# Kernel optimization log

Hardware: AMD Instinct MI355X
Metric: run time of the kernel (lower is better)

## Reference

```python
import jax
import jax.numpy as jnp
from jax import lax
import numpy as np

D_MODEL = 1024
BATCH = 4
SEQ = 8192
DEPTH = 4

CTX_LEN = 256
GRID_W = 64
HEAD_DIM = 64
NA_HEADS = 8
NA_WIDTH = NA_HEADS * HEAD_DIM
NA_KH = 8
NA_KW = 16
LRU_WIDTH = D_MODEL // 2
LRU_BLOCKS = 8
LRU_BLOCK_DIM = LRU_WIDTH // LRU_BLOCKS
LRU_C = 8.0
CONV_W = 4
SWA_Q_HEADS = 8
SWA_KV_HEADS = 2
SWA_Q_WIDTH = SWA_Q_HEADS * HEAD_DIM
SWA_KV_WIDTH = SWA_KV_HEADS * HEAD_DIM
SWA_WINDOW = 128
SWA_BLOCK = 128
ROPE_BASE = 10000.0
D_FF = 4 * D_MODEL
NORM_EPS = 1e-6
MASK_VALUE = -1e30
IN_SIZES = (NA_WIDTH, NA_WIDTH, NA_WIDTH, LRU_WIDTH, LRU_WIDTH, SWA_Q_WIDTH, SWA_KV_WIDTH, SWA_KV_WIDTH, D_MODEL, D_MODEL, D_MODEL)
IN_SPLITS = tuple(sum(IN_SIZES[:i + 1]) for i in range(len(IN_SIZES) - 1))
IN_WIDTH = sum(IN_SIZES)
BRANCH_SIZES = (NA_WIDTH, LRU_WIDTH, SWA_Q_WIDTH)
BRANCH_SPLITS = (NA_WIDTH, NA_WIDTH + LRU_WIDTH)
MIX_WIDTH = sum(BRANCH_SIZES)


def rms_norm(x, g):
    xf = x.astype(jnp.float32)
    y = xf * lax.rsqrt(jnp.mean(xf * xf, axis=-1, keepdims=True) + NORM_EPS)
    return (y * g.astype(jnp.float32)).astype(x.dtype)


def modulate(h, shift, scale):
    return h * (1 + scale) + shift


def heads(t, n):
    return t.reshape(*t.shape[:-1], n, HEAD_DIM)


def axial_rope(n_tokens):
    t = jnp.arange(n_tokens, dtype=jnp.int32)
    row = (t // GRID_W).astype(jnp.float32)
    col = (t % GRID_W).astype(jnp.float32)
    n_freq = HEAD_DIM // 4
    inv_freq = ROPE_BASE ** (-jnp.arange(n_freq, dtype=jnp.float32) / n_freq)
    ang = jnp.concatenate([row[:, None] * inv_freq, col[:, None] * inv_freq], axis=-1)
    return jnp.cos(ang), jnp.sin(ang)


def apply_rope(t, cos, sin):
    tf = t.astype(jnp.float32)
    half = HEAD_DIM // 2
    t1, t2 = tf[..., :half], tf[..., half:]
    cs, sn = cos[None, :, None, :], sin[None, :, None, :]
    return jnp.concatenate([t1 * cs - t2 * sn, t2 * cs + t1 * sn], axis=-1).astype(t.dtype)


def context_attention(q, k, v, sink):
    B, T, H, d = q.shape
    G = k.shape[2]
    R = H // G
    qg = q.reshape(B, T, G, R, d)
    s = jnp.einsum('btgrd,bsgd->bgrts', qg, k, preferred_element_type=jnp.float32) * (d ** -0.5)
    if sink is not None:
        sk = jnp.broadcast_to(sink.astype(jnp.float32).reshape(1, G, R, 1, 1), (B, G, R, T, 1))
        s = jnp.concatenate([s, sk], axis=-1)
    p = jax.nn.softmax(s, axis=-1)
    if sink is not None:
        p = p[..., :-1]
    o = jnp.einsum('bgrts,bsgd->btgrd', p.astype(v.dtype), v)
    return o.reshape(B, T, H, d)


def neighbourhood_attention(q, k, v, kc, vc, rpb):
    B, S, H, d = q.shape
    rows = S // GRID_W
    kh = min(NA_KH, rows)
    kw = NA_KW
    scale = d ** -0.5
    qg = q.reshape(B, rows, GRID_W, H, d)
    kg = k.reshape(B, rows, GRID_W, H, d)
    vg = v.reshape(B, rows, GRID_W, H, d)
    col = np.arange(GRID_W)
    col_start = np.clip(col - kw // 2, 0, GRID_W - kw)
    col_idx = col_start[:, None] + np.arange(kw)[None, :]
    dc = col_idx - col[:, None] + (NA_KW - 1)
    rpb_c = rpb[:, :, dc]

    def one_row(r):
        rs = jnp.clip(r - kh // 2, 0, rows - kh)
        kn = lax.dynamic_slice_in_dim(kg, rs, kh, axis=1)[:, :, col_idx]
        vn = lax.dynamic_slice_in_dim(vg, rs, kh, axis=1)[:, :, col_idx]
        qr = lax.dynamic_index_in_dim(qg, r, axis=1, keepdims=False)
        s_loc = jnp.einsum('bwhd,biwjhd->bhwij', qr, kn, preferred_element_type=jnp.float32) * scale
        dr = rs + jnp.arange(kh) - r + (NA_KH - 1)
        bias = jnp.take(rpb_c, dr, axis=1).transpose(0, 2, 1, 3)
        s_loc = s_loc + bias.astype(jnp.float32)[None]
        s_ctx = jnp.einsum('bwhd,bchd->bhwc', qr, kc, preferred_element_type=jnp.float32) * scale
        logits = jnp.concatenate([s_loc.reshape(B, H, GRID_W, kh * kw), s_ctx], axis=-1)
        p = jax.nn.softmax(logits, axis=-1)
        p_loc = p[..., :kh * kw].reshape(B, H, GRID_W, kh, kw).astype(v.dtype)
        p_ctx = p[..., kh * kw:].astype(v.dtype)
        return (jnp.einsum('bhwij,biwjhd->bwhd', p_loc, vn)
                + jnp.einsum('bhwc,bchd->bwhd', p_ctx, vc))

    out = lax.map(one_row, jnp.arange(rows))
    return out.transpose(1, 0, 2, 3, 4).reshape(B, S, H, d)


def sliding_window_attention(q, k, v, kc, vc, sink):
    B, S, H, d = q.shape
    G = k.shape[2]
    R = H // G
    blk = SWA_BLOCK
    nb = S // blk
    qb = q.reshape(B, nb, blk, G, R, d)

    def band(t):
        tp = jnp.pad(t, ((0, 0), (blk, blk), (0, 0), (0, 0))).reshape(B, nb + 2, blk, G, d)
        return jnp.concatenate([tp[:, :-2], tp[:, 1:-1], tp[:, 2:]], axis=2)

    kb, vb = band(k), band(v)
    qpos = np.arange(blk)[:, None]
    kpos = np.arange(3 * blk)[None, :] - blk
    kabs = np.arange(nb)[:, None] * blk + kpos
    valid = ((np.abs(kpos - qpos) <= SWA_WINDOW)[None]
             & ((kabs >= 0) & (kabs < S))[:, None, :])
    scale = d ** -0.5
    s_loc = jnp.einsum('bnqgrd,bnkgd->bngrqk', qb, kb, preferred_element_type=jnp.float32) * scale
    s_loc = jnp.where(valid[None, :, None, None], s_loc, MASK_VALUE)
    s_ctx = jnp.einsum('bnqgrd,bcgd->bngrqc', qb, kc, preferred_element_type=jnp.float32) * scale
    sk = jnp.broadcast_to(sink.astype(jnp.float32).reshape(1, 1, G, R, 1, 1), (B, nb, G, R, blk, 1))
    p = jax.nn.softmax(jnp.concatenate([s_loc, s_ctx, sk], axis=-1), axis=-1)
    n_loc = 3 * blk
    p_loc = p[..., :n_loc].astype(v.dtype)
    p_ctx = p[..., n_loc:-1].astype(v.dtype)
    o = (jnp.einsum('bngrqk,bnkgd->bnqgrd', p_loc, vb)
         + jnp.einsum('bngrqc,bcgd->bnqgrd', p_ctx, vc))
    return o.reshape(B, S, H, d)


def centred_dwconv(x, w, b):
    T = x.shape[1]
    left = CONV_W // 2
    right = CONV_W - 1 - left
    xp = jnp.pad(x, ((0, 0), (left, right), (0, 0)))
    y = xp[:, 0:T] * w[0]
    for i in range(1, CONV_W):
        y = y + xp[:, i:i + T] * w[i]
    return y + b


def block_diag_linear(x, w, b):
    xb = x.reshape(*x.shape[:-1], LRU_BLOCKS, LRU_BLOCK_DIM)
    y = jnp.einsum('...nc,ncd->...nd', xb, w)
    return y.reshape(x.shape) + b


def rglru_coeffs(u, w_a, b_a, w_x, b_x, lam):
    r = jax.nn.sigmoid(block_diag_linear(u, w_a, b_a).astype(jnp.float32))
    i = jax.nn.sigmoid(block_diag_linear(u, w_x, b_x).astype(jnp.float32))
    log_a = -LRU_C * r * jax.nn.softplus(-lam.astype(jnp.float32))
    a = jnp.exp(log_a)
    mult = jnp.sqrt(-jnp.expm1(2.0 * log_a))
    return a, mult * i * u.astype(jnp.float32)


def linear_scan(a, b, h0, reverse):
    if reverse:
        a, b = jnp.flip(a, axis=1), jnp.flip(b, axis=1)
    b = b.at[:, 0].add(a[:, 0] * h0)

    def combine(l, r):
        return l[0] * r[0], r[0] * l[1] + r[1]

    _, h = lax.associative_scan(combine, (a, b), axis=1)
    return jnp.flip(h, axis=1) if reverse else h


def rg_lru_bidirectional(u_lat, u_ctx, w_a, b_a, w_x, b_x, lam):
    B, _, C = u_lat.shape
    y_lat = jnp.zeros(u_lat.shape, jnp.float32)
    y_ctx = jnp.zeros(u_ctx.shape, jnp.float32)
    for d in range(2):
        rev = d == 1
        a_c, b_c = rglru_coeffs(u_ctx, w_a[d], b_a[d], w_x[d], b_x[d], lam[d])
        h_c = linear_scan(a_c, b_c, jnp.zeros((B, C), jnp.float32), rev)
        h_c_final = h_c[:, 0] if rev else h_c[:, -1]
        a_l, b_l = rglru_coeffs(u_lat, w_a[d], b_a[d], w_x[d], b_x[d], lam[d])
        h_l = linear_scan(a_l, b_l, h_c_final, rev)
        y_lat = y_lat + h_l
        y_ctx = y_ctx + h_c
    return y_lat, y_ctx


def merge_branches(ys, gates, w_branch, w_out):
    w_parts = jnp.split(w_branch, BRANCH_SPLITS, axis=0)
    m = jax.nn.sigmoid(gates[0]) * (ys[0] @ w_parts[0])
    for y, g, w in zip(ys[1:], gates[1:], w_parts[1:]):
        m = m + jax.nn.sigmoid(g) * (y @ w)
    return m @ w_out


def sq_relu_mlp(h, w1, w2):
    return jnp.square(jax.nn.relu(h @ w1)) @ w2


def setup_inputs(seed: int = 0) -> dict:
    key = jax.random.key(seed)
    ks = jax.random.split(key, 24)
    f32 = jnp.float32
    L = DEPTH

    def nrm(k, shape, s):
        return s * jax.random.normal(k, shape, f32)

    u = jax.random.uniform(ks[16], (L, 2, LRU_WIDTH), f32, 0.9, 0.999)
    a0 = u ** (1.0 / LRU_C)
    lru_lambda = jnp.log(a0) - jnp.log1p(-a0)
    return {
        'x': nrm(ks[0], (BATCH, SEQ, D_MODEL), 1.0),
        'c': nrm(ks[1], (BATCH, D_MODEL), 1.0),
        'ctx': nrm(ks[2], (BATCH, CTX_LEN, D_MODEL), 1.0),
        'c_ctx': nrm(ks[3], (D_MODEL,), 1.0),
        'w_mod': nrm(ks[4], (L, D_MODEL, 6 * D_MODEL), 0.5 * D_MODEL ** -0.5),
        'b_mod': nrm(ks[5], (L, 6 * D_MODEL), 0.02),
        'norm1_g': 1.0 + nrm(ks[6], (L, D_MODEL), 0.05),
        'norm2_g': 1.0 + nrm(ks[7], (L, D_MODEL), 0.05),
        'w_in': nrm(ks[8], (L, D_MODEL, IN_WIDTH), D_MODEL ** -0.5),
        'na_rpb': nrm(ks[9], (L, NA_HEADS, 2 * NA_KH - 1, 2 * NA_KW - 1), 0.1),
        'conv_w': nrm(ks[10], (L, CONV_W, LRU_WIDTH), CONV_W ** -0.5),
        'conv_b': nrm(ks[11], (L, LRU_WIDTH), 0.01),
        'lru_wa': nrm(ks[12], (L, 2, LRU_BLOCKS, LRU_BLOCK_DIM, LRU_BLOCK_DIM), LRU_BLOCK_DIM ** -0.5),
        'lru_ba': nrm(ks[13], (L, 2, LRU_WIDTH), 0.01),
        'lru_wx': nrm(ks[14], (L, 2, LRU_BLOCKS, LRU_BLOCK_DIM, LRU_BLOCK_DIM), LRU_BLOCK_DIM ** -0.5),
        'lru_bx': nrm(ks[15], (L, 2, LRU_WIDTH), 0.01),
        'lru_lambda': lru_lambda,
        'swa_sink': nrm(ks[17], (L, SWA_Q_HEADS), 0.5),
        'w_branch': nrm(ks[18], (L, MIX_WIDTH, D_MODEL), NA_WIDTH ** -0.5),
        'w_out': nrm(ks[19], (L, D_MODEL, D_MODEL), D_MODEL ** -0.5),
        'w_ff1': nrm(ks[20], (L, D_MODEL, D_FF), D_MODEL ** -0.5),
        'w_ff2': nrm(ks[21], (L, D_FF, D_MODEL), D_FF ** -0.5),
        'final_g': 1.0 + nrm(ks[22], (D_MODEL,), 0.05),
    }


def reference(x, c, ctx, c_ctx, w_mod, b_mod, norm1_g, norm2_g, w_in, na_rpb, conv_w, conv_b,
              lru_wa, lru_ba, lru_wx, lru_bx, lru_lambda, swa_sink, w_branch, w_out, w_ff1, w_ff2, final_g):
    dt = x.dtype
# ... rest of the reference not shown
```

## Files before the change

### kernel.hip

```cpp
#include <hip/hip_runtime.h>
#include <hip/hip_cooperative_groups.h>
#include <cstdio>
#include <cstdint>
namespace cg = cooperative_groups;

#ifndef N_LAUNCHES
#define N_LAUNCHES 1
#endif

#ifndef USE_XCD_BAR
#define USE_XCD_BAR 1
#endif
#ifndef PROBE_MASK
#define PROBE_MASK 0
#endif
#define LAS __attribute__((address_space(3)))
typedef unsigned short bf16_t;
typedef short bf16x8 __attribute__((ext_vector_type(8)));
typedef short s16x4 __attribute__((ext_vector_type(4)));
typedef float f32x4 __attribute__((ext_vector_type(4)));
typedef unsigned u32x4 __attribute__((ext_vector_type(4)));
typedef unsigned u32x2 __attribute__((ext_vector_type(2)));

constexpr int D = 1024, NB = 4, S = 8192, CTX = 256, ML = NB * S, MC = NB * CTX, MT = ML + MC, NL = 4, DFF = 4096;
constexpr int PW = 5760;
constexpr int C_QA = 0, C_KA = 512, C_XB = 1024, C_GB = 1536, C_QS = 2048, C_KS = 2560, C_GA = 2688, C_GR = 3712, C_GS = 4736;
constexpr int VTOK = 8448;
constexpr int WIN = 6400;
constexpr size_t MiB = 1u << 20;
constexpr size_t WS_XC = 0, WS_H = 4 * MiB, WS_P = 70 * MiB, WS_VTA = WS_P + (size_t)MT * PW * 2, WS_VTS = WS_VTA + (size_t)NB * 8 * 64 * VTOK * 2,
                 WS_WB = WS_VTS + (size_t)NB * 2 * 64 * VTOK * 2, WS_MOD = WS_WB + 21 * MiB, WS_SUM = WS_MOD + MiB / 2, WS_LW = WS_SUM + 5 * MiB / 2, WS_BAR = WS_LW + MiB, WS_END = WS_BAR + 16384;
constexpr int WB_BR = 0, WB_OUT = 3 * 524288, WB_FF1 = WB_OUT + 1048576, WB_FF2 = WB_FF1 + 4194304;
constexpr int LDS_BYTES = 131072 + 64;
constexpr float LOG2E = 1.4426950408889634f;
constexpr float NEGBIG = -3.0e38f;

struct KArgs {
    const float *x, *c, *ctx, *c_ctx, *w_mod, *b_mod, *norm1_g, *norm2_g, *w_in, *na_rpb, *conv_w, *conv_b, *lru_wa, *lru_ba, *lru_wx, *lru_bx, *lru_lambda,
        *swa_sink, *w_branch, *w_out, *w_ff1, *w_ff2, *final_g;
    float* out; unsigned char* ws; int ph_lo, ph_hi;
};

typedef __bf16 bf16x2_t __attribute__((ext_vector_type(2)));
typedef float f32x2_t __attribute__((ext_vector_type(2)));
__device__ __forceinline__ unsigned pk2(float lo, float hi) { f32x2_t v = {lo, hi}; bf16x2_t r = __builtin_convertvector(v, bf16x2_t); return __builtin_bit_cast(unsigned, r); }
__device__ __forceinline__ float bf2f(unsigned short b) { return __uint_as_float(((unsigned)b) << 16); }
__device__ __forceinline__ float bflo(unsigned w) { return __uint_as_float(w << 16); }
__device__ __forceinline__ float bfhi(unsigned w) { return __uint_as_float(w & 0xffff0000u); }
__device__ __forceinline__ float fexp2(float x) { return __builtin_amdgcn_exp2f(x); }
__device__ __forceinline__ float frcp(float x) { return __builtin_amdgcn_rcpf(x); }
__device__ __forceinline__ int lane_id_asm() { int l; asm volatile("v_mbcnt_lo_u32_b32 %0, -1, 0\n\tv_mbcnt_hi_u32_b32 %0, -1, %0" : "=v"(l)); return l; }
__device__ __forceinline__ float wave_sum(float v) {
#pragma unroll
    for (int o = 1; o < 64; o <<= 1) v += __shfl_xor(v, o);
    return v;
}
#define MFMA16(a, b, c) __builtin_amdgcn_mfma_f32_16x16x32_bf16((a), (b), (c), 0, 0, 0)

namespace pg8 {
constexpr int BM = 256, BK = 64, HALF = 128, HTB = HALF * BK * 2, STAGE_BYTES = 8 * HTB, NXCD = 8, WGM = 8;
__host__ __device__ __forceinline__ int lds_byte(int r, int c) { const int st = (r >> 4) * 2 + (c >> 5), rr = r & 15, cc = c & 31, ob = rr * 64 + cc * 2; return st * 1024 + (ob ^ (((ob >> 9) & 1) << 5)); }
__host__ __device__ __forceinline__ void stage_rc(int b, int& R, int& C) { const int st = b / 1024, sb = b % 1024, swz = sb ^ (((sb >> 9) & 1) << 5); R = (st >> 1) * 16 + swz / 64; C = (st & 1) * 32 + (swz % 64) / 2; }
__host__ __device__ __forceinline__ int perm32(int rho) { const int n = rho >> 4, i = rho & 15; return 8 * (i >> 2) + 4 * n + (i & 3); }

struct Unit { int pm, pn, sub; };
struct Gemm { const bf16_t* A; const bf16_t* Bt; int nsub; };
struct Order {
    int nM, nN, nwg, G, c, nsub;
    __device__ void init(int M, int N, int G_, int c_, int nsub_) { nM = M / BM; nN = N / BM; nwg = nM * nN; G = G_; c = c_; nsub = nsub_; }
    __device__ bool next(int i, Unit& u) const {
        const int ti = i / nsub; u.sub = i - ti * nsub;
        const long L = (long)ti * G + c; if (L >= nwg) return false;
        int wgid = (int)L; { const int q = nwg / NXCD, r = nwg % NXCD, xcd = wgid % NXCD, off = wgid / NXCD; wgid = (xcd < r ? xcd * (q + 1) : r * (q + 1) + (xcd - r) * q) + off; }
        const int nig = WGM * nN, gid = wgid / nig, fm = gid * WGM, gsz = (nM - fm) < WGM ? (nM - fm) : WGM;
        u.pm = fm + ((wgid % nig) % gsz); u.pn = (wgid % nig) / gsz; return true;
    }
};

template <class Epi, int LDA, int LDB, int K, int A0 = 0, int A1 = 0, int A2 = 0, int BS = 0>
__device__ __forceinline__ void gemm_phase(LAS unsigned char* lds, const Gemm g, const Order& S, const Epi& E, int wid) {
    const int lane = lane_id_asm(), tid = wid * 64 + lane, wr = wid >> 2, wc = wid & 3, fr = lane & 15, fq = lane >> 4;
    constexpr int nt = K / BK;
    unsigned voffA[2], voffB[2];
#pragma unroll
    for (int i = 0; i < 2; ++i) { int R, C; stage_rc(tid * 16 + i * 8192, R, C); const int Rb = Epi::PERM ? ((R & ~31) + perm32(R & 31)) : R;
        voffA[i] = (unsigned)(R * LDA + C) * 2u; voffB[i] = (unsigned)(Rb * LDB + C) * 2u; }
    constexpr size_t kstep = (size_t)(BK * 2);
    constexpr size_t hstepA = (size_t)HALF * LDA * 2, hstepB = (size_t)HALF * LDB * 2;
    constexpr size_t tstepA = 2 * hstepA, tstepB = 2 * hstepB;
    const unsigned ldsw = (unsigned)wid * 1024u;
    const int aoff = lds_byte(wr * 64 + fr, fq * 8), boff = lds_byte(wc * 32 + fr, fq * 8);
#define PG8_SA(b, h) (((b) * 2 + (h)) * HTB)
#define PG8_SB(b, h) ((4 + (b) * 2 + (h)) * HTB)
#define PG8_STAGE(bufoff, gbase, voff) do { _Pragma("unroll") for (int _i = 0; _i < 2; ++_i) \
        __builtin_amdgcn_global_load_lds((const unsigned*)((const char*)(gbase) + (voff)[_i]), (LAS unsigned*)(lds + (bufoff) + ldsw + _i * 8192), 16, 0, 0); } while (0)
#define PG8_LDA(dst, b, h) do { _Pragma("unroll") for (int m = 0; m < 4; ++m) _Pragma("unroll") for (int k = 0; k < 2; ++k) dst[m][k] = *(const LAS bf16x8*)(lds + PG8_SA(b, h) + aoff + m * 2048 + k * 1024); } while (0)
#define PG8_LDB(dst, b, h) do { _Pragma("unroll") for (int n = 0; n < 2; ++n) _Pragma("unroll") for (int k = 0; k < 2; ++k) dst[n][k] = *(const LAS bf16x8*)(lds + PG8_SB(b, h) + boff + n * 2048 + k * 1024); } while (0)
#define PG8_MMA(ai, bj, At, Bt) do { __builtin_amdgcn_s_setprio(1); _Pragma("unroll") for (int m = 0; m < 4; ++m) _Pragma("unroll") for (int n = 0; n < 2; ++n) _Pragma("unroll") for (int k = 0; k < 2; ++k) \
        acc[ai][bj][m][n] = __builtin_amdgcn_mfma_f32_16x16x32_bf16(Bt[n][k], At[m][k], acc[ai][bj][m][n], 0, 0, 0); __builtin_amdgcn_s_setprio(0); } while (0)
#define PG8_WAIT_V(n) asm volatile("s_waitcnt vmcnt(" #n ")" ::: "memory")
#define PG8_WAIT_L(n) asm volatile("s_waitcnt lgkmcnt(" #n ")" ::: "memory")
#define PG8_BAR __builtin_amdgcn_s_barrier()
#define PG8_SCHED __builtin_amdgcn_sched_barrier(0)
    Unit cur, nxt; int ui = 0;
    if (!S.next(0, cur)) return;
    f32x4 acc[2][2][4][2];
#pragma unroll
    for (int a = 0; a < 2; ++a)
#pragma unroll
        for (int b = 0; b < 2; ++b)
#pragma unroll
            for (int m = 0; m < 4; ++m)
#pragma unroll
                for (int n = 0; n < 2; ++n) acc[a][b][m][n] = (f32x4){0.f, 0.f, 0.f, 0.f};
    bf16x8 At[4][2], B0[2][2], B1[2][2];
    const char* cA = (const char*)(g.A + (cur.sub == 0 ? A0 : (cur.sub == 1 ? A1 : A2))) + (size_t)cur.pm * tstepA; const char* cB = (const char*)(g.Bt + (cur.sub * BS)) + (size_t)cur.pn * tstepB;
    PG8_STAGE(PG8_SB(0, 0), cB, voffB); PG8_STAGE(PG8_SA(0, 0), cA, voffA); PG8_STAGE(PG8_SB(0, 1), cB + hstepB, voffB); PG8_STAGE(PG8_SA(0, 1), cA + hstepA, voffA);
    if (wr == 1) PG8_BAR;
    PG8_WAIT_V(4); PG8_BAR;
    PG8_STAGE(PG8_SB(1, 0), cB + kstep, voffB); PG8_STAGE(PG8_SA(1, 0), cA + kstep, voffA); PG8_STAGE(PG8_SB(1, 1), cB + hstepB + kstep, voffB);
    PG8_WAIT_V(6); PG8_BAR;
    for (;;) {
        const bool has_next = S.next(ui + 1, nxt);
        const char* nA = has_next ? (const char*)(g.A + (nxt.sub == 0 ? A0 : (nxt.sub == 1 ? A1 : A2))) + (size_t)nxt.pm * tstepA : cA; const char* nB = has_next ? (const char*)(g.Bt + (nxt.sub * BS)) + (size_t)nxt.pn * tstepB : cB;
        for (int t = 0; t < nt; t += 2) {
            const bool last = (t == nt - 2);
            const char* a1 = cA + (size_t)(t + 1) * kstep;
            const char* a2 = last ? nA : cA + (size_t)(t + 2) * kstep; const char* b2 = last ? nB : cB + (size_t)(t + 2) * kstep;
            const char* a3 = a2 + kstep; const char* b3 = b2 + kstep;
            PG8_LDB(B0, 0, 0); PG8_SCHED; PG8_LDA(At, 0, 0); PG8_STAGE(PG8_SA(1, 1), a1 + hstepA, voffA);
            PG8_WAIT_L(8); PG8_BAR; PG8_WAIT_L(0); PG8_MMA(0, 0, At, B0); PG8_BAR; PG8_SCHED;
            PG8_LDB(B1, 0, 1); PG8_STAGE(PG8_SB(0, 0), b2, voffB);
            PG8_BAR; PG8_WAIT_L(0); PG8_MMA(0, 1, At, B1); PG8_BAR;
            PG8_LDA(At, 0, 1); PG8_STAGE(PG8_SA(0, 0), a2, voffA);
            PG8_BAR; PG8_WAIT_L(0); PG8_MMA(1, 0, At, B0); PG8_BAR; PG8_SCHED;
            PG8_STAGE(PG8_SB(0, 1), b2 + hstepB, voffB);
            PG8_WAIT_V(6); PG8_BAR; PG8_MMA(1, 1, At, B1); PG8_BAR;
            PG8_LDB(B0, 1, 0); PG8_SCHED; PG8_LDA(At, 1, 0); PG8_STAGE(PG8_SA(0, 1), a2 + hstepA, voffA);
            PG8_WAIT_L(8); PG8_BAR; PG8_WAIT_L(0); PG8_MMA(0, 0, At, B0); PG8_BAR; PG8_SCHED;
            PG8_LDB(B1, 1, 1); PG8_STAGE(PG8_SB(1, 0), b3, voffB);
            PG8_BAR; PG8_WAIT_L(0); PG8_MMA(0, 1, At, B1); PG8_BAR;
            PG8_LDA(At, 1, 1); PG8_STAGE(PG8_SA(1, 0), a3, voffA);
            PG8_BAR; PG8_WAIT_L(0); PG8_MMA(1, 0, At, B0); PG8_BAR; PG8_SCHED;
            PG8_STAGE(PG8_SB(1, 1), b3 + hstepB, voffB);
            PG8_WAIT_V(6); PG8_BAR; PG8_MMA(1, 1, At, B1); PG8_BAR;
        }
        E(acc, cur, wr, wc, fr, fq);
        if (!has_next) break;
        if (!(Epi::KEEP && cur.sub + 1 < g.nsub)) {
#pragma unroll
            for (int a = 0; a < 2; ++a)
#pragma unroll
                for (int b = 0; b < 2; ++b)
#pragma unroll
                    for (int m = 0; m < 4; ++m)
#pragma unroll
                        for (int n = 0; n < 2; ++n) acc[a][b][m][n] = (f32x4){0.f, 0.f, 0.f, 0.f};
        }
        cur = nxt; cA = nA; cB = nB; ++ui;
    }
    PG8_WAIT_V(0);
    if (wr == 0) PG8_BAR;
    PG8_BAR;
#undef PG8_SA
#undef PG8_SB
#undef PG8_STAGE
#undef PG8_LDA
#undef PG8_LDB
#undef PG8_MMA
#undef PG8_WAIT_V
#undef PG8_WAIT_L
#undef PG8_BAR
#undef PG8_SCHED
}
}

typedef f32x4 AccT[2][2][4][2];
// ... 13 lines not shown
#pragma unroll
                    for (int m = 0; m < 4; ++m) { bf16_t* rowp = P + (size_t)(row0 + ai * 128 + m * 16) * PW + pc + wc * 32 + 8 * fq;
                        const f32x4 v0 = acc[ai][bj][m][0], v1 = acc[ai][bj][m][1];
                        u32x4 w; w.x = pk2(v0[0], v0[1]); w.y = pk2(v0[2], v0[3]); w.z = pk2(v1[0], v1[1]); w.w = pk2(v1[2], v1[3]);
                        *(u32x4*)rowp = w; }
            } else {
                const bool isS = (u.pn == 10); bf16_t* VT = isS ? VTs : VTa; const int nh = isS ? 2 : 8;
                const int cl = (isS ? 0 : 256 * (u.pn - 11) + 128 * bj) + 32 * wc + 8 * fq;
#pragma unroll
                for (int ai = 0; ai < 2; ++ai)
#pragma unroll
                    for (int m = 0; m < 4; ++m) { const int tok = tokbase + wr * 64 + fr + ai * 128 + m * 16;
#pragma unroll
                        for (int n = 0; n < 2; ++n) { const f32x4 v = acc[ai][bj][m][n]; const unsigned w0 = pk2(v[0], v[1]), w1 = pk2(v[2], v[3]);
                            const int c = cl + 4 * n; bf16_t* base = VT + ((size_t)(b * nh + (c >> 6)) * 64 + (c & 63)) * VTOK + tok;
                            base[0] = (bf16_t)(w0 & 0xffff); base[VTOK] = (bf16_t)(w0 >> 16); base[2 * VTOK] = (bf16_t)(w1 & 0xffff); base[3 * VTOK] = (bf16_t)(w1 >> 16); } }
            }
        }
    }
};
struct EpiMerge {
    static constexpr bool PERM = true, KEEP = true;
    const bf16_t* P; bf16_t* Mo;
    __device__ __forceinline__ void operator()(AccT& acc, const pg8::Unit& u, int wr, int wc, int fr, int fq) const {
        const int row0 = u.pm * 256 + wr * 64 + fr, col0 = u.pn * 256 + wc * 32 + 8 * fq;
        const int gc = (u.sub == 0) ? C_GA : (u.sub == 1 ? C_GR : C_GS), gn = (u.sub == 0) ? C_GR : C_GS;
        const bool lastsub = (u.sub == 2);
#pragma unroll
        for (int ai = 0; ai < 2; ++ai)
#pragma unroll
            for (int m = 0; m < 4; ++m) { const size_t row = (size_t)(row0 + ai * 128 + m * 16);
#pragma unroll
                for (int bj = 0; bj < 2; ++bj) { const int col = col0 + bj * 128;
                    const u32x4 wcur = *(const u32x4*)(P + row * PW + gc + col);
                    u32x4 wnx = wcur; if (!lastsub) wnx = *(const u32x4*)(P + row * PW + gn + col);
                    float f[8];
#pragma unroll
                    for (int q = 0; q < 4; ++q) {
                        const float c0 = bflo(wcur[q]), c1 = bfhi(wcur[q]), n0 = bflo(wnx[q]), n1 = bfhi(wnx[q]);
                        const float d0 = 1.f + fexp2(fminf(-c0 * LOG2E, 100.f)), d1 = 1.f + fexp2(fminf(-c1 * LOG2E, 100.f));
                        const float u0 = lastsub ? 1.f : 1.f + fexp2(fminf(-n0 * LOG2E, 100.f)), u1 = lastsub ? 1.f : 1.f + fexp2(fminf(-n1 * LOG2E, 100.f));
                        f[2 * q] = u0 * frcp(d0); f[2 * q + 1] = u1 * frcp(d1);
                    }
                    f32x4 v0 = acc[ai][bj][m][0], v1 = acc[ai][bj][m][1];
                    v0[0] *= f[0]; v0[1] *= f[1]; v0[2] *= f[2]; v0[3] *= f[3]; v1[0] *= f[4]; v1[1] *= f[5]; v1[2] *= f[6]; v1[3] *= f[7];
                    acc[ai][bj][m][0] = v0; acc[ai][bj][m][1] = v1;
                    if (lastsub) { u32x4 w; w.x = pk2(v0[0], v0[1]); w.y = pk2(v0[2], v0[3]); w.z = pk2(v1[0], v1[1]); w.w = pk2(v1[2], v1[3]);
                        *(u32x4*)(Mo + row * D + col) = w; }
                } }
    }
};
struct EpiRes {
    static constexpr bool PERM = false, KEEP = false;
    float* XL; float* XCp; const float* modl; int gidx; bool dry;
    __device__ __forceinline__ void operator()(AccT& acc, const pg8::Unit& u, int wr, int wc, int fr, int fq) const {
        const int trow = u.pm * 256, row0 = trow + wr * 64 + fr, col0 = u.pn * 256 + wc * 32 + 4 * fq;
        const int v = trow < ML ? (trow >> 13) : 4;
        float* Xb = trow < ML ? XL + (size_t)row0 * D : XCp + (size_t)(row0 - ML) * D;
        f32x4 gv[2][2];
#pragma unroll
        for (int bj = 0; bj < 2; ++bj)
#pragma unroll
            for (int n = 0; n < 2; ++n) gv[bj][n] = *(const f32x4*)(modl + v * 6144 + gidx * 1024 + col0 + bj * 128 + n * 16);
#pragma unroll
        for (int ai = 0; ai < 2; ++ai)
#pragma unroll
            for (int m = 0; m < 4; ++m) { float* rowp = Xb + (size_t)(ai * 128 + m * 16) * D + col0;
#pragma unroll
                for (int bj = 0; bj < 2; ++bj)
#pragma unroll
                    for (int n = 0; n < 2; ++n) { f32x4* p = (f32x4*)(rowp + bj * 128 + n * 16); f32x4 xv = *p; xv += gv[bj][n] * acc[ai][bj][m][n]; if (!dry) *p = xv; } }
    }
};
struct EpiFF1 {
    static constexpr bool PERM = true, KEEP = false;
    bf16_t* Hd;
    __device__ __forceinline__ void operator()(AccT& acc, const pg8::Unit& u, int wr, int wc, int fr, int fq) const {
        const int row0 = u.pm * 256 + wr * 64 + fr, col0 = u.pn * 256 + wc * 32 + 8 * fq;
#pragma unroll
        for (int ai = 0; ai < 2; ++ai)
#pragma unroll
            for (int m = 0; m < 4; ++m) { bf16_t* rowp = Hd + (size_t)(row0 + ai * 128 + m * 16) * DFF + col0;
#pragma unroll
                for (int bj = 0; bj < 2; ++bj) { f32x4 v0 = acc[ai][bj][m][0], v1 = acc[ai][bj][m][1];
#pragma unroll
                    for (int j = 0; j < 4; ++j) { const float a = fmaxf(v0[j], 0.f), b = fmaxf(v1[j], 0.f); v0[j] = a * a; v1[j] = b * b; }
                    u32x4 w; w.x = pk2(v0[0], v0[1]); w.y = pk2(v0[2], v0[3]); w.z = pk2(v1[0], v1[1]); w.w = pk2(v1[2], v1[3]);
                    *(u32x4*)(rowp + bj * 128) = w; } }
    }
};

__device__ __forceinline__ void transpose_item(const float* W, int ldn, int k0, int nsrc0, bf16_t* WT, int ldt, int ndst0, LAS float* scr, int lane) {
#pragma unroll 8
    for (int i = 0; i < 32; ++i) { const int kk = 2 * i + (lane >> 5); scr[kk * 33 + (lane & 31)] = W[(size_t)(k0 + kk) * ldn + nsrc0 + (lane & 31)]; }
    asm volatile("s_waitcnt lgkmcnt(0)" ::: "memory");
    const int c = lane & 7;
#pragma unroll
    for (int j = 0; j < 4; ++j) { const int n = (lane >> 3) + 8 * j; const LAS float* s = scr + (8 * c) * 33 + n;
        u32x4 o; o.x = pk2(s[0 * 33], s[1 * 33]); o.y = pk2(s[2 * 33], s[3 * 33]); o.z = pk2(s[4 * 33], s[5 * 33]); o.w = pk2(s[6 * 33], s[7 * 33]);
        *(u32x4*)(WT + (size_t)(ndst0 + n) * ldt + k0 + 8 * c) = o; }
    asm volatile("s_waitcnt lgkmcnt(0)" ::: "memory");
}
__device__ __forceinline__ void conv_seg(int& base, int gw, int NGW, const float* W, int K, int ldn, int nsrc0, int ncols, bf16_t* WT, int ldt, int ndst0, LAS float* scr, int lane) {
    const int nblk = ncols / 32, nitems = (K / 64) * nblk;
    int first = base + (((gw - base) % NGW) + NGW) % NGW;
    for (int it = first; it < base + nitems; it += NGW) { const int r = it - base, kb = r / nblk, nb = r - kb * nblk;
        transpose_item(W, ldn, 64 * kb, nsrc0 + 32 * nb, WT, ldt, ndst0 + 32 * nb, scr, lane); }
    base += nitems;
}
__device__ __forceinline__ void convert_stage_a(const KArgs& a, int l, int gw, int NGW, LAS float* scr, int) {
    const int lane = lane_id_asm();
    const float* W = a.w_in + (size_t)l * D * WIN; bf16_t* WT = (bf16_t*)(a.ws + WS_WB); int base = 0;
    conv_seg(base, gw, NGW, W, D, WIN, 0, 1024, WT, D, 0, scr, lane);
    conv_seg(base, gw, NGW, W, D, WIN, 1536, 1024, WT, D, 1024, scr, lane);
    conv_seg(base, gw, NGW, W, D, WIN, 2560, 512, WT, D, 2048, scr, lane);
    conv_seg(base, gw, NGW, W, D, WIN, 3072, 256, WT, D, 2560, scr, lane);
    conv_seg(base, gw, NGW, W, D, WIN, 1024, 512, WT, D, 2816, scr, lane);
    conv_seg(base, gw, NGW, W, D, WIN, 3328, 3072, WT, D, 3328, scr, lane);
}
__device__ __forceinline__ void convert_stage_b(const KArgs& a, int l, int gw, int NGW, LAS float* scr, int) {
    const int lane = lane_id_asm();
    bf16_t* WB = (bf16_t*)(a.ws + WS_WB); int base = 0;
    const float* wbr = a.w_branch + (size_t)l * 1536 * D;
    for (int i = 0; i < 3; ++i) conv_seg(base, gw, NGW, wbr + (size_t)i * 512 * D, 512, D, 0, D, WB + WB_BR + i * 524288, 512, 0, scr, lane);
    conv_seg(base, gw, NGW, a.w_out + (size_t)l * D * D, D, D, 0, D, WB + WB_OUT, D, 0, scr, lane);
    conv_seg(base, gw, NGW, a.w_ff1 + (size_t)l * D * DFF, D, DFF, 0, DFF, WB + WB_FF1, D, 0, scr, lane);
    conv_seg(base, gw, NGW, a.w_ff2 + (size_t)l * DFF * D, DFF, D, 0, D, WB + WB_FF2, DFF, 0, scr, lane);
}

__device__ __forceinline__ void phase0(const KArgs& a, LAS unsigned char* lds, int gw, int NGW, int wave, int lane) {
    LAS float* cond = (LAS float*)lds;
    LAS float* red = (LAS float*)(lds + 20480);
    const int tid = wave * 64 + lane;
    for (int i = tid; i < 5 * D; i += 512) { const int v = i >> 10, k = i & 1023; const float cv = v < 4 ? a.c[v * D + k] : a.c_ctx[k]; cond[i] = cv / (1.f + __expf(-cv)); }
    __syncthreads();
    float* mods = (float*)(a.ws + WS_MOD);
    const int col = tid & 127, kq = tid >> 7;
    for (int task = blockIdx.x; task < NL * 48; task += gridDim.x) {
        const int l = task / 48, cc = (task % 48) * 128 + col;
        const float* W = a.w_mod + (size_t)l * D * 6144 + cc;
        float s0 = 0.f, s1 = 0.f, s2 = 0.f, s3 = 0.f, s4 = 0.f;
#pragma unroll 8
        for (int k = kq * 256; k < kq * 256 + 256; ++k) { const float w = W[(size_t)k * 6144];
            s0 += w * cond[k]; s1 += w * cond[1024 + k]; s2 += w * cond[2048 + k]; s3 += w * cond[3072 + k]; s4 += w * cond[4096 + k]; }
        red[(kq * 5 + 0) * 128 + col] = s0; red[(kq * 5 + 1) * 128 + col] = s1; red[(kq * 5 + 2) * 128 + col] = s2; red[(kq * 5 + 3) * 128 + col] = s3; red[(kq * 5 + 4) * 128 + col] = s4;
        __syncthreads();
        for (int o = tid; o < 5 * 128; o += 512) { const int v = o >> 7, c2 = o & 127, ccol = (task % 48) * 128 + c2;
            const float r = red[(0 * 5 + v) * 128 + c2] + red[(1 * 5 + v) * 128 + c2] + red[(2 * 5 + v) * 128 + c2] + red[(3 * 5 + v) * 128 + c2];
            mods[((size_t)l * 5 + v) * 6144 + ccol] = r + a.b_mod[l * 6144 + ccol]; }
        __syncthreads();
    }
    __syncthreads();
    LAS float* scr = (LAS float*)(lds + 32768 + wave * 8448);
    bf16_t* LW = (bf16_t*)(a.ws + WS_LW);
    for (int it = gw; it < NL * 2 * 2 * 8 * 2; it += NGW) { const int half = it & 1, mi = it >> 1, n = mi & 7, mat = (mi >> 3) & 1, ld = mi >> 4;
        const float* W = (mat ? a.lru_wx : a.lru_wa) + ((size_t)ld * 8 + n) * 4096;
        transpose_item(W, 64, 0, 32 * half, LW + ((size_t)(ld * 2 + mat) * 8 + n) * 4096, 64, 32 * half, scr, lane); }
    convert_stage_a(a, 0, gw, NGW, scr, lane);
}

__device__ __forceinline__ void norm_phase(const KArgs& a, int l, bool second, int nrows, int gw, int NGW, int lane) {
    const bool first_read = (l == 0 && !second);
    const float* srcL = first_read ? a.x : a.out; const float* srcC = first_read ? a.ctx : (const float*)(a.ws + WS_XC);
    float* XC = (float*)(a.ws + WS_XC); bf16_t* H = (bf16_t*)(a.ws + WS_H);
    const float* g = (second ? a.norm2_g : a.norm1_g) + l * D; const float* modl = (const float*)(a.ws + WS_MOD) + (size_t)l * 5 * 6144; const int sidx = second ? 3 : 0;
    for (int row = gw; row < nrows; row += NGW) {
        const float* src = row < ML ? srcL + (size_t)row * D : srcC + (size_t)(row - ML) * D; const int v = row < ML ? (row >> 13) : 4;
        const f32x4* xr = (const f32x4*)src + lane; f32x4 xv[4]; float s = 0.f;
#pragma unroll
        for (int j = 0; j < 4; ++j) { xv[j] = xr[64 * j]; s += (xv[j][0] * xv[j][0] + xv[j][1] * xv[j][1]) + (xv[j][2] * xv[j][2] + xv[j][3] * xv[j][3]); }
        const float rstd = 1.0f / sqrtf(wave_sum(s) * (1.f / D) + 1e-6f);
        if (first_read) { f32x4* cp = (f32x4*)(row < ML ? a.out + (size_t)row * D : XC + (size_t)(row - ML) * D) + lane;
#pragma unroll
            for (int j = 0; j < 4; ++j) cp[64 * j] = xv[j]; }
        u32x2* o8 = (u32x2*)(H + (size_t)row * D) + lane;
#pragma unroll
        for (int j = 0; j < 4; ++j) { const int c = 4 * lane + 256 * j; const f32x4 gg = *(const f32x4*)(g + c), sh = *(const f32x4*)(modl + v * 6144 + sidx * 1024 + c), sc = *(const f32x4*)(modl + v * 6144 + (sidx + 1) * 1024 + c);
            f32x4 h = xv[j] * rstd * gg * (sc + 1.0f) + sh; u32x2 w; w.x = pk2(h[0], h[1]); w.y = pk2(h[2], h[3]); o8[64 * j] = w; }
    }
}
__device__ __forceinline__ void final_norm(const KArgs& a, int gw, int NGW, int lane) {
    for (int row = gw; row < ML; row += NGW) {
        f32x4* xr = (f32x4*)(a.out + (size_t)row * D) + lane; f32x4 xv[4]; float s = 0.f;
#pragma unroll
        for (int j = 0; j < 4; ++j) { xv[j] = xr[64 * j]; s += (xv[j][0] * xv[j][0] + xv[j][1] * xv[j][1]) + (xv[j][2] * xv[j][2] + xv[j][3] * xv[j][3]); }
        const float rstd = 1.0f / sqrtf(wave_sum(s) * (1.f / D) + 1e-6f);
#pragma unroll
        for (int j = 0; j < 4; ++j) { const f32x4 gg = *(const f32x4*)(a.final_g + 4 * lane + 256 * j); xr[64 * j] = xv[j] * rstd * gg; }
    }
}

struct AttnSt { f32x4 o[4]; float m, l; };
struct KVF { bf16x8 k[4]; bf16x8 v[4]; };
__device__ __forceinline__ void kv_load(KVF& f, const bf16_t* k0p, const bf16_t* k1p, const bf16_t* vp) {
    f.k[0] = *(const bf16x8*)k0p; f.k[1] = *(const bf16x8*)(k0p + 32); f.k[2] = *(const bf16x8*)k1p; f.k[3] = *(const bf16x8*)(k1p + 32);
#pragma unroll
    for (int dt = 0; dt < 4; ++dt) f.v[dt] = *(const bf16x8*)(vp + (size_t)dt * 16 * VTOK);
}
template <class BiasF>
__device__ __forceinline__ void attn_compute(AttnSt& st, const KVF& f, const bf16x8 (&qf)[2], BiasF bias) {
    f32x4 s0 = {0.f, 0.f, 0.f, 0.f}, s1 = {0.f, 0.f, 0.f, 0.f};
    s0 = MFMA16(f.k[0], qf[0], s0); s0 = MFMA16(f.k[1], qf[1], s0); s1 = MFMA16(f.k[2], qf[0], s1); s1 = MFMA16(f.k[3], qf[1], s1);
    float t[8]; const float SC = 0.125f * LOG2E;
#pragma unroll
    for (int j = 0; j < 4; ++j) { t[j] = bias(j, s0[j] * SC); t[4 + j] = bias(4 + j, s1[j] * SC); }
    float bm = fmaxf(fmaxf(fmaxf(t[0], t[1]), fmaxf(t[2], t[3])), fmaxf(fmaxf(t[4], t[5]), fmaxf(t[6], t[7])));
    bm = fmaxf(bm, __shfl_xor(bm, 16)); bm = fmaxf(bm, __shfl_xor(bm, 32));
    const float mn = fmaxf(st.m, bm), alpha = fexp2(st.m - mn); st.m = mn;
    float ls = 0.f;
#pragma unroll
    for (int j = 0; j < 8; ++j) { t[j] = fexp2(t[j] - mn); ls += t[j]; }
    st.l = st.l * alpha + ls;
    u32x4 pw; pw.x = pk2(t[0], t[1]); pw.y = pk2(t[2], t[3]); pw.z = pk2(t[4], t[5]); pw.w = pk2(t[6], t[7]);
    const bf16x8 pf = __builtin_bit_cast(bf16x8, pw);
#pragma unroll
    for (int dt = 0; dt < 4; ++dt) { st.o[dt] *= alpha; st.o[dt] = MFMA16(f.v[dt], pf, st.o[dt]); }
}
__device__ __forceinline__ void attn_init(AttnSt& st) {
#pragma unroll
    for (int dt = 0; dt < 4; ++dt) st.o[dt] = (f32x4){0.f, 0.f, 0.f, 0.f};
    st.m = -1.0e30f; st.l = 0.f;
}
__device__ __forceinline__ void attn_store(const AttnSt& st, float lextra, bf16_t* orow, int lane, bool dry) {
// ... 255 lines not shown
__device__ __forceinline__ void xcd_barrier(const XcdBarrier& b) {
    asm volatile("s_waitcnt vmcnt(0)" ::: "memory");
    __syncthreads();
    if (threadIdx.x == 0) {
        unsigned* bar = b.bar;
        __builtin_amdgcn_s_waitcnt(0);
        unsigned nloc = b.st[0], nx = b.st[1];
        if (nloc == 0u) { xcd_barrier_complete(bar, b.x, nloc, nx); b.st[0] = nloc; b.st[1] = nx; }
        const unsigned old = xb_add(&bar[XB_XSUB(b.x)], 1u);
        const unsigned gen = old / nloc;
        if (old + 1u == (gen + 1u) * nloc) {
            __builtin_amdgcn_fence(__ATOMIC_RELEASE, "agent");
            asm volatile("s_waitcnt vmcnt(0)" ::: "memory");
            const unsigned og = xb_add(&bar[XB_TOP], 1u);
            const unsigned tg = og / nx;
            if (og + 1u == (tg + 1u) * nx) xb_add(&bar[XB_TOPGEN], 1u);
            else XB_SPIN(xb_ld(&bar[XB_TOPGEN]) == tg, bar);
            __builtin_amdgcn_fence(__ATOMIC_ACQUIRE, "agent");
            xb_add(&bar[XB_XGEN(b.x)], 1u);
            asm volatile("s_waitcnt vmcnt(0)" ::: "memory");
        } else {
            XB_SPIN(xb_ld(&bar[XB_XGEN(b.x)]) == gen, bar);
            __builtin_amdgcn_fence(__ATOMIC_ACQUIRE, "agent");
            asm volatile("s_waitcnt vmcnt(0)" ::: "memory");
        }
    }
    __syncthreads();
}

__global__ void __launch_bounds__(512, 2) fwd_kernel(KArgs a) {
    extern __shared__ __attribute__((aligned(16))) unsigned char smem[];
    LAS unsigned char* lds = (LAS unsigned char*)smem;
    cg::grid_group grid = cg::this_grid();
    const int G = gridDim.x, NGW = G * 8;
    const int wave = __builtin_amdgcn_readfirstlane(threadIdx.x >> 6);
    volatile LAS unsigned* bst = (volatile LAS unsigned*)(lds + 131072);
    if (threadIdx.x < 2) bst[threadIdx.x] = 0u;
    __syncthreads();
    XcdBarrier xbar; xbar.bar = (unsigned*)(a.ws + WS_BAR); xbar.x = 0; xbar.st = bst;
    if (a.ph_hi - a.ph_lo > 1) xbar = xcd_barrier_post((unsigned*)(a.ws + WS_BAR), bst);
    for (int ph = a.ph_lo; ph < a.ph_hi; ++ph) {
        bf16_t* P = (bf16_t*)(a.ws + WS_P); bf16_t* H = (bf16_t*)(a.ws + WS_H); bf16_t* WB = (bf16_t*)(a.ws + WS_WB);
        float* XC = (float*)(a.ws + WS_XC);
        int lane = lane_id_asm(); const int gw = blockIdx.x * 8 + wave;
        if (ph == 0) phase0(a, lds, gw, NGW, wave, lane);
        else if (ph == 37) final_norm(a, gw, NGW, lane);
        else {
            const int l = (ph - 1) / 9, k = (ph - 1) % 9; const bool lastl = (l == NL - 1); const int Mrows = lastl ? ML : MT;
            const float* modl = (const float*)(a.ws + WS_MOD) + (size_t)l * 5 * 6144;
            const int reps = ((PROBE_MASK >> k) & 1) ? 2 : 1;
            for (int rep = 0; rep < reps; ++rep) { const bool dry = (rep + 1 < reps);
            if (rep) { xcd_barrier(xbar); lane = lane_id_asm(); }
            if (k == 0) {
                norm_phase(a, l, false, MT, gw, NGW, lane);
                if (l > 0) convert_stage_a(a, l, gw, NGW, (LAS float*)(lds + wave * 8448), lane);
            } else if (k == 1) {
                pg8::Gemm g{H, WB, 1}; pg8::Order So; So.init(MT, WIN, G, blockIdx.x, 1);
                EpiIn E{P, (bf16_t*)(a.ws + WS_VTA), (bf16_t*)(a.ws + WS_VTS)};
                #ifndef NO_EPIIN
                pg8::gemm_phase<EpiIn, D, D, D>(lds, g, So, E, wave);
#endif
            } else if (k == 2) {
                convert_stage_b(a, l, gw, NGW, (LAS float*)(lds + wave * 8448), lane);
                rope_k_phase(a, gw, NGW, lane, dry);
                constexpr int N1 = NB * 66 * 8 * 2, N2 = N1 + NB * 128 * 8 * 4 / 2, N3 = N2 + NB * 8 * 16;
                unsigned* ctr = (unsigned*)(a.ws + WS_BAR) + 8 * (2 * l + 0 + 2 * NL * rep);
                for (;;) {
                    int it = 0; if (lane == 0) it = (int)__hip_atomic_fetch_add(ctr, 1u, __ATOMIC_RELAXED, __HIP_MEMORY_SCOPE_AGENT);
                    it = __builtin_amdgcn_readfirstlane(it);
                    if (it >= (lastl ? N2 : N3)) break;
                    if (it < N1) lru_pass1_item(a, l, it, lane);
                    else if (it < N2) { na_item(a, l, 2 * (it - N1), lane, dry); na_item(a, l, 2 * (it - N1) + 1, lane, dry); }
                    else ctx_item(a, l, it - N2, false, lane, dry);
                }
            } else if (k == 3) {
                constexpr int N1 = NB * 66 * 8, N2 = N1 + NB * 4 * 512, N3 = N2 + NB * 8 * 16;
                unsigned* ctr = (unsigned*)(a.ws + WS_BAR) + 8 * (2 * l + 1 + 2 * NL * rep);
                for (;;) {
                    int it = 0; if (lane == 0) it = (int)__hip_atomic_fetch_add(ctr, 1u, __ATOMIC_RELAXED, __HIP_MEMORY_SCOPE_AGENT);
                    it = __builtin_amdgcn_readfirstlane(it);
                    if (it >= (lastl ? N2 : N3)) break;
                    if (it < N1) lru_pass2_item(a, l, it, lane, dry);
                    else if (it < N2) swa_item(a, l, it - N1, lane, dry);
                    else ctx_item(a, l, it - N2, true, lane, dry);
                }
            } else if (k == 4) {
                pg8::Gemm g{P, WB + WB_BR, 3}; pg8::Order So; So.init(Mrows, D, G, blockIdx.x, 3);
                EpiMerge E{P, H};
                #ifndef NO_EPIMERGE
                pg8::gemm_phase<EpiMerge, PW, 512, 512, C_QA, C_GB, C_QS, 524288>(lds, g, So, E, wave);
#endif
            } else if (k == 5) {
                pg8::Gemm g{H, WB + WB_OUT, 1}; pg8::Order So; So.init(Mrows, D, G, blockIdx.x, 1);
                EpiRes E{a.out, XC, modl, 2, dry};
#ifndef NO_EPIRES
                pg8::gemm_phase<EpiRes, D, D, D>(lds, g, So, E, wave);
#endif
            } else if (k == 8) {
                pg8::Gemm g{P, WB + WB_FF2, 1}; pg8::Order So; So.init(Mrows, D, G, blockIdx.x, 1);
                EpiRes E{a.out, XC, modl, 5, dry};
#ifndef NO_EPIRES
                pg8::gemm_phase<EpiRes, DFF, DFF, DFF>(lds, g, So, E, wave);
#endif
            } else if (k == 6) {
                norm_phase(a, l, true, Mrows, gw, NGW, lane);
            } else if (k == 7) {
                pg8::Gemm g{H, WB + WB_FF1, 1}; pg8::Order So; So.init(Mrows, DFF, G, blockIdx.x, 1);
                EpiFF1 E{P};
                #ifndef NO_EPIFF1
                pg8::gemm_phase<EpiFF1, D, D, D>(lds, g, So, E, wave);
#endif
            }
            }
        }
        if (ph + 1 < a.ph_hi) { if (ph == 0 || !USE_XCD_BAR) { __syncthreads(); grid.sync(); } else xcd_barrier(xbar); if ((PROBE_MASK >> 9) & 1) xcd_barrier(xbar); }
    }
}

extern "C" void kernel_launch(void* const* d_in, const int* in_sizes, int n_in, void* d_out, int out_size, void* d_ws, size_t ws_size, hipStream_t stream) {
    static int grid = 0;
    if (grid == 0) {
        if (n_in != 23 || ws_size < WS_END) { fprintf(stderr, "kernel_launch: unexpected n_in %d or ws_size %zu (< %zu)\n", n_in, ws_size, (size_t)WS_END); grid = -1; return; }
        int dev = 0, cus = 0, per_cu = 0;
        hipGetDevice(&dev); hipDeviceGetAttribute(&cus, hipDeviceAttributeMultiprocessorCount, dev);
        if (hipFuncSetAttribute((const void*)fwd_kernel, hipFuncAttributeMaxDynamicSharedMemorySize, LDS_BYTES) != hipSuccess) { fprintf(stderr, "hipFuncSetAttribute failed\n"); grid = -1; return; }
        if (hipOccupancyMaxActiveBlocksPerMultiprocessor(&per_cu, (const void*)fwd_kernel, 512, LDS_BYTES) != hipSuccess || per_cu < 1) { fprintf(stderr, "occupancy query: %d\n", per_cu); per_cu = 1; }
        (void)hipGetLastError();
        grid = cus;
    }
    if (grid < 0) return;
    KArgs a{};
    const float** f = (const float**)&a;
    for (int i = 0; i < 23; ++i) f[i] = (const float*)d_in[i];
    a.out = (float*)d_out; a.ws = (unsigned char*)d_ws;
#if N_LAUNCHES == 1
    a.ph_lo = 0; a.ph_hi = 38;
    if (hipMemsetAsync((unsigned char*)d_ws + WS_BAR, 0, XCD_BAR_WORDS * 4, stream) != hipSuccess) { fprintf(stderr, "memset failed\n"); return; }
    void* args[] = {&a};
    hipError_t e = hipLaunchCooperativeKernel((const void*)fwd_kernel, dim3(grid), dim3(512), args, LDS_BYTES, stream);
    if (e != hipSuccess) fprintf(stderr, "cooperative launch failed: %s (grid %d)\n", hipGetErrorString(e), grid);
#else
    for (int ph = 0; ph < 38; ++ph) { a.ph_lo = ph; a.ph_hi = ph + 1; hipLaunchKernelGGL(fwd_kernel, dim3(grid), dim3(512), LDS_BYTES, stream, a); }
#endif
}
```

Baseline: 10.12 ms.

## Split-K the context-row tiles of residual GEMMs and reduce partials in the norm phase

The out-projection and FF2 GEMMs now tile only the latent rows normally. The context rows (MC/256 tiles) are split along K into 4 or 8 slices whose scaled partial products go to a new workspace buffer. The following norm phase adds these partials to the context residual stream and writes it back. The aim is to spread the small context tail across more workgroups to fix tail imbalance, at the cost of extra partial-buffer traffic and a serial reduction in the norm phase.

```diff
diff --git a/kernel.hip b/kernel.hip
--- a/kernel.hip
+++ b/kernel.hip
@@ -29,7 +29,7 @@
 constexpr int WIN = 6400;
 constexpr size_t MiB = 1u << 20;
 constexpr size_t WS_XC = 0, WS_H = 4 * MiB, WS_P = 70 * MiB, WS_VTA = WS_P + (size_t)MT * PW * 2, WS_VTS = WS_VTA + (size_t)NB * 8 * 64 * VTOK * 2,
-                 WS_WB = WS_VTS + (size_t)NB * 2 * 64 * VTOK * 2, WS_MOD = WS_WB + 21 * MiB, WS_SUM = WS_MOD + MiB / 2, WS_LW = WS_SUM + 5 * MiB / 2, WS_BAR = WS_LW + MiB, WS_END = WS_BAR + 16384;
+                 WS_WB = WS_VTS + (size_t)NB * 2 * 64 * VTOK * 2, WS_MOD = WS_WB + 21 * MiB, WS_SUM = WS_MOD + MiB / 2, WS_LW = WS_SUM + 5 * MiB / 2, WS_BAR = WS_LW + MiB, WS_PART = WS_P + 264 * MiB, WS_END = WS_BAR + 16384;
 constexpr int WB_BR = 0, WB_OUT = 3 * 524288, WB_FF1 = WB_OUT + 1048576, WB_FF2 = WB_FF1 + 4194304;
 constexpr int LDS_BYTES = 131072 + 64;
 constexpr float LOG2E = 1.4426950408889634f;
@@ -63,14 +63,19 @@
 __host__ __device__ __forceinline__ void stage_rc(int b, int& R, int& C) { const int st = b / 1024, sb = b % 1024, swz = sb ^ (((sb >> 9) & 1) << 5); R = (st >> 1) * 16 + swz / 64; C = (st & 1) * 32 + (swz % 64) / 2; }
 __host__ __device__ __forceinline__ int perm32(int rho) { const int n = rho >> 4, i = rho & 15; return 8 * (i >> 2) + 4 * n + (i & 3); }
 
-struct Unit { int pm, pn, sub; };
+struct Unit { int pm, pn, sub, koff, nt, split, ks; };
 struct Gemm { const bf16_t* A; const bf16_t* Bt; int nsub; };
 struct Order {
-    int nM, nN, nwg, G, c, nsub;
-    __device__ void init(int M, int N, int G_, int c_, int nsub_) { nM = M / BM; nN = N / BM; nwg = nM * nN; G = G_; c = c_; nsub = nsub_; }
+    int nM, nN, nwg, G, c, nsub, ntK;
+    int xM, KS;
+    __device__ void init(int M, int N, int G_, int c_, int nsub_, int K, int xM_ = 0, int KS_ = 1) { nM = M / BM; nN = N / BM; nwg = nM * nN; G = G_; c = c_; nsub = nsub_; ntK = K / BK; xM = xM_; KS = KS_; }
     __device__ bool next(int i, Unit& u) const {
-        const int ti = i / nsub; u.sub = i - ti * nsub;
-        const long L = (long)ti * G + c; if (L >= nwg) return false;
+        const int ti = i / nsub; u.sub = i - ti * nsub; u.koff = 0; u.nt = ntK; u.split = 0; u.ks = 0;
+        const long L = (long)ti * G + c;
+        if (L >= nwg) {
+            const int idx = (int)(L - nwg); if (idx >= xM * nN * KS) return false;
+            const int t = idx / KS, ks = idx - t * KS; u.pm = nM + t / nN; u.pn = t % nN; u.nt = ntK / KS; u.koff = ks * u.nt * BK; u.split = 1; u.ks = ks; return true;
+        }
         int wgid = (int)L; { const int q = nwg / NXCD, r = nwg % NXCD, xcd = wgid % NXCD, off = wgid / NXCD; wgid = (xcd < r ? xcd * (q + 1) : r * (q + 1) + (xcd - r) * q) + off; }
         const int nig = WGM * nN, gid = wgid / nig, fm = gid * WGM, gsz = (nM - fm) < WGM ? (nM - fm) : WGM;
         u.pm = fm + ((wgid % nig) % gsz); u.pn = (wgid % nig) / gsz; return true;
@@ -80,7 +85,6 @@
 template <class Epi, int LDA, int LDB, int K, int A0 = 0, int A1 = 0, int A2 = 0, int BS = 0>
 __device__ __forceinline__ void gemm_phase(LAS unsigned char* lds, const Gemm g, const Order& S, const Epi& E, int wid) {
     const int lane = lane_id_asm(), tid = wid * 64 + lane, wr = wid >> 2, wc = wid & 3, fr = lane & 15, fq = lane >> 4;
-    constexpr int nt = K / BK;
     unsigned voffA[2], voffB[2];
 #pragma unroll
     for (int i = 0; i < 2; ++i) { int R, C; stage_rc(tid * 16 + i * 8192, R, C); const int Rb = Epi::PERM ? ((R & ~31) + perm32(R & 31)) : R;
@@ -114,7 +118,7 @@
 #pragma unroll
                 for (int n = 0; n < 2; ++n) acc[a][b][m][n] = (f32x4){0.f, 0.f, 0.f, 0.f};
     bf16x8 At[4][2], B0[2][2], B1[2][2];
-    const char* cA = (const char*)(g.A + (cur.sub == 0 ? A0 : (cur.sub == 1 ? A1 : A2))) + (size_t)cur.pm * tstepA; const char* cB = (const char*)(g.Bt + (cur.sub * BS)) + (size_t)cur.pn * tstepB;
+    const char* cA = (const char*)(g.A + (cur.sub == 0 ? A0 : (cur.sub == 1 ? A1 : A2)) + cur.koff) + (size_t)cur.pm * tstepA; const char* cB = (const char*)(g.Bt + (cur.sub * BS) + cur.koff) + (size_t)cur.pn * tstepB;
     PG8_STAGE(PG8_SB(0, 0), cB, voffB); PG8_STAGE(PG8_SA(0, 0), cA, voffA); PG8_STAGE(PG8_SB(0, 1), cB + hstepB, voffB); PG8_STAGE(PG8_SA(0, 1), cA + hstepA, voffA);
     if (wr == 1) PG8_BAR;
     PG8_WAIT_V(4); PG8_BAR;
@@ -122,7 +126,8 @@
     PG8_WAIT_V(6); PG8_BAR;
     for (;;) {
         const bool has_next = S.next(ui + 1, nxt);
-        const char* nA = has_next ? (const char*)(g.A + (nxt.sub == 0 ? A0 : (nxt.sub == 1 ? A1 : A2))) + (size_t)nxt.pm * tstepA : cA; const char* nB = has_next ? (const char*)(g.Bt + (nxt.sub * BS)) + (size_t)nxt.pn * tstepB : cB;
+        const char* nA = has_next ? (const char*)(g.A + (nxt.sub == 0 ? A0 : (nxt.sub == 1 ? A1 : A2)) + nxt.koff) + (size_t)nxt.pm * tstepA : cA; const char* nB = has_next ? (const char*)(g.Bt + (nxt.sub * BS) + nxt.koff) + (size_t)nxt.pn * tstepB : cB;
+        const int nt = cur.nt;
         for (int t = 0; t < nt; t += 2) {
             const bool last = (t == nt - 2);
             const char* a1 = cA + (size_t)(t + 1) * kstep;
@@ -242,7 +247,7 @@
 };
 struct EpiRes {
     static constexpr bool PERM = false, KEEP = false;
-    float* XL; float* XCp; const float* modl; int gidx; bool dry;
+    float* XL; float* XCp; const float* modl; int gidx; bool dry; float* PART;
     __device__ __forceinline__ void operator()(AccT& acc, const pg8::Unit& u, int wr, int wc, int fr, int fq) const {
         const int trow = u.pm * 256, row0 = trow + wr * 64 + fr, col0 = u.pn * 256 + wc * 32 + 4 * fq;
         const int v = trow < ML ? (trow >> 13) : 4;
@@ -259,7 +264,9 @@
 #pragma unroll
                 for (int bj = 0; bj < 2; ++bj)
 #pragma unroll
-                    for (int n = 0; n < 2; ++n) { f32x4* p = (f32x4*)(rowp + bj * 128 + n * 16); f32x4 xv = *p; xv += gv[bj][n] * acc[ai][bj][m][n]; if (!dry) *p = xv; } }
+                    for (int n = 0; n < 2; ++n) { f32x4* p = (f32x4*)(rowp + bj * 128 + n * 16);
+                        if (u.split) { const f32x4 dv = gv[bj][n] * acc[ai][bj][m][n]; if (!dry) *(f32x4*)(PART + ((size_t)u.ks * MC + (row0 - ML) + ai * 128 + m * 16) * D + col0 + bj * 128 + n * 16) = dv; }
+                        else { f32x4 xv = *p; xv += gv[bj][n] * acc[ai][bj][m][n]; if (!dry) *p = xv; } } }
     }
 };
 struct EpiFF1 {
@@ -349,7 +356,7 @@
     convert_stage_a(a, 0, gw, NGW, scr, lane);
 }
 
-__device__ __forceinline__ void norm_phase(const KArgs& a, int l, bool second, int nrows, int gw, int NGW, int lane) {
+__device__ __forceinline__ void norm_phase(const KArgs& a, int l, bool second, int nrows, int gw, int NGW, int lane, int npart) {
     const bool first_read = (l == 0 && !second);
     const float* srcL = first_read ? a.x : a.out; const float* srcC = first_read ? a.ctx : (const float*)(a.ws + WS_XC);
     float* XC = (float*)(a.ws + WS_XC); bf16_t* H = (bf16_t*)(a.ws + WS_H);
@@ -358,7 +365,18 @@
         const float* src = row < ML ? srcL + (size_t)row * D : srcC + (size_t)(row - ML) * D; const int v = row < ML ? (row >> 13) : 4;
         const f32x4* xr = (const f32x4*)src + lane; f32x4 xv[4]; float s = 0.f;
 #pragma unroll
-        for (int j = 0; j < 4; ++j) { xv[j] = xr[64 * j]; s += (xv[j][0] * xv[j][0] + xv[j][1] * xv[j][1]) + (xv[j][2] * xv[j][2] + xv[j][3] * xv[j][3]); }
+        for (int j = 0; j < 4; ++j) xv[j] = xr[64 * j];
+        if (row >= ML && npart > 0) {
+            const float* PART = (const float*)(a.ws + WS_PART);
+            for (int sp = 0; sp < npart; ++sp) { const f32x4* pr = (const f32x4*)(PART + ((size_t)sp * MC + (row - ML)) * D) + lane;
+#pragma unroll
+                for (int j = 0; j < 4; ++j) xv[j] += pr[64 * j]; }
+            f32x4* xw = (f32x4*)(XC + (size_t)(row - ML) * D) + lane;
+#pragma unroll
+            for (int j = 0; j < 4; ++j) xw[64 * j] = xv[j];
+        }
+#pragma unroll
+        for (int j = 0; j < 4; ++j) s += (xv[j][0] * xv[j][0] + xv[j][1] * xv[j][1]) + (xv[j][2] * xv[j][2] + xv[j][3] * xv[j][3]);
         const float rstd = 1.0f / sqrtf(wave_sum(s) * (1.f / D) + 1e-6f);
         if (first_read) { f32x4* cp = (f32x4*)(row < ML ? a.out + (size_t)row * D : XC + (size_t)(row - ML) * D) + lane;
 #pragma unroll
@@ -720,10 +738,10 @@
             for (int rep = 0; rep < reps; ++rep) { const bool dry = (rep + 1 < reps);
             if (rep) { xcd_barrier(xbar); lane = lane_id_asm(); }
             if (k == 0) {
-                norm_phase(a, l, false, MT, gw, NGW, lane);
+                norm_phase(a, l, false, MT, gw, NGW, lane, l > 0 ? 8 : 0);
                 if (l > 0) convert_stage_a(a, l, gw, NGW, (LAS float*)(lds + wave * 8448), lane);
             } else if (k == 1) {
-                pg8::Gemm g{H, WB, 1}; pg8::Order So; So.init(MT, WIN, G, blockIdx.x, 1);
+                pg8::Gemm g{H, WB, 1}; pg8::Order So; So.init(MT, WIN, G, blockIdx.x, 1, D);
                 EpiIn E{P, (bf16_t*)(a.ws + WS_VTA), (bf16_t*)(a.ws + WS_VTS)};
                 #ifndef NO_EPIIN
                 pg8::gemm_phase<EpiIn, D, D, D>(lds, g, So, E, wave);
@@ -753,27 +771,27 @@
                     else ctx_item(a, l, it - N2, true, lane, dry);
                 }
             } else if (k == 4) {
-                pg8::Gemm g{P, WB + WB_BR, 3}; pg8::Order So; So.init(Mrows, D, G, blockIdx.x, 3);
+                pg8::Gemm g{P, WB + WB_BR, 3}; pg8::Order So; So.init(Mrows, D, G, blockIdx.x, 3, 512);
                 EpiMerge E{P, H};
                 #ifndef NO_EPIMERGE
                 pg8::gemm_phase<EpiMerge, PW, 512, 512, C_QA, C_GB, C_QS, 524288>(lds, g, So, E, wave);
 #endif
             } else if (k == 5) {
-                pg8::Gemm g{H, WB + WB_OUT, 1}; pg8::Order So; So.init(Mrows, D, G, blockIdx.x, 1);
-                EpiRes E{a.out, XC, modl, 2, dry};
+                pg8::Gemm g{H, WB + WB_OUT, 1}; pg8::Order So; So.init(ML, D, G, blockIdx.x, 1, D, lastl ? 0 : MC / 256, 4);
+                EpiRes E{a.out, XC, modl, 2, dry, (float*)(a.ws + WS_PART)};
 #ifndef NO_EPIRES
                 pg8::gemm_phase<EpiRes, D, D, D>(lds, g, So, E, wave);
 #endif
             } else if (k == 8) {
-                pg8::Gemm g{P, WB + WB_FF2, 1}; pg8::Order So; So.init(Mrows, D, G, blockIdx.x, 1);
-                EpiRes E{a.out, XC, modl, 5, dry};
+                pg8::Gemm g{P, WB + WB_FF2, 1}; pg8::Order So; So.init(ML, D, G, blockIdx.x, 1, DFF, lastl ? 0 : MC / 256, 8);
+                EpiRes E{a.out, XC, modl, 5, dry, (float*)(a.ws + WS_PART)};
 #ifndef NO_EPIRES
                 pg8::gemm_phase<EpiRes, DFF, DFF, DFF>(lds, g, So, E, wave);
 #endif
             } else if (k == 6) {
-                norm_phase(a, l, true, Mrows, gw, NGW, lane);
+                norm_phase(a, l, true, Mrows, gw, NGW, lane, lastl ? 0 : 4);
             } else if (k == 7) {
-                pg8::Gemm g{H, WB + WB_FF1, 1}; pg8::Order So; So.init(Mrows, DFF, G, blockIdx.x, 1);
+                pg8::Gemm g{H, WB + WB_FF1, 1}; pg8::Order So; So.init(Mrows, DFF, G, blockIdx.x, 1, D);
                 EpiFF1 E{P};
                 #ifndef NO_EPIFF1
                 pg8::gemm_phase<EpiFF1, D, D, D>(lds, g, So, E, wave);
```

Measured after the change: 9.935 ms. Within noise of the previous version (-1.8%).
